# Kernel tuning notes

Measured on AMD Instinct MI355X. Metric: run time of the kernel, lower is better.

The kernel has to match this reference:

```python
import math
import jax
import jax.numpy as jnp
from jax import lax
import numpy as np

D_MODEL = 1024
BATCH = 16
SEQ = 256
DEPTH = 2
DEC_BATCH = 4
DEC_SEQ = 1024
PAST_LEN = 256

GRID_W = 64
D_MIX = 1024
Q_BLK = 128
ROPE_BASE = 10000.0
NORM_EPS = 1e-6
NEG_INF = -1e30
F32 = jnp.float32
W_A = 256
H_A = 4
N_A = 64
LORA_W = 64
LORA_A = 64
GN_EPS = 64e-5
W_B = 256
H_B = 4
KV_B = 2
G_B = 2
HD_B = 64
WINDOW = 128
W_C = 256
NB_C = 4
BS_C = 64
CONV_W = 4
C_RG = 8.0
W_D = 256
H_D = 4
DQ_D = 32
HD_D = 64

PROJ_SIZES = (W_A, W_A, W_A, LORA_W, LORA_A, W_A,
              H_B * HD_B, KV_B * HD_B, KV_B * HD_B, W_B,
              W_C, W_C,
              H_D * 2 * DQ_D, H_D * 2 * DQ_D, H_D * HD_D, W_D)
P_TOTAL = 3456


def split_cols(p):
    idx = np.cumsum(PROJ_SIZES)[:-1].tolist()
    return jnp.split(p, idx, axis=-1)


def rms_norm(x, g, eps=NORM_EPS):
    xf = x.astype(F32)
    y = xf * lax.rsqrt(jnp.mean(jnp.square(xf), -1, keepdims=True) + eps)
    return (y * g.astype(F32)).astype(x.dtype)


def grid_positions(n_tok):
    rows = n_tok // GRID_W
    row = jnp.repeat(jnp.arange(rows), GRID_W).astype(F32)
    col = jnp.tile(jnp.arange(GRID_W), rows).astype(F32)
    return row, col


def rope_1d(x, pos):
    d = x.shape[-1]
    inv = ROPE_BASE ** (-jnp.arange(0, d, 2, dtype=F32) / d)
    ang = pos[:, None] * inv[None]
    shape = (1, x.shape[1]) + (1,) * (x.ndim - 3) + (d // 2,)
    cos = jnp.cos(ang).reshape(shape)
    sin = jnp.sin(ang).reshape(shape)
    xf = x.astype(F32)
    x1, x2 = xf[..., :d // 2], xf[..., d // 2:]
    return jnp.concatenate([x1 * cos - x2 * sin, x1 * sin + x2 * cos], -1).astype(x.dtype)


def rope_2d(x, row, col):
    h = x.shape[-1] // 2
    return jnp.concatenate([rope_1d(x[..., :h], row), rope_1d(x[..., h:], col)], -1)


def over_query_blocks(fn, q):
    b, t = q.shape[:2]
    nb = t // Q_BLK
    qb = jnp.moveaxis(q.reshape((b, nb, Q_BLK) + q.shape[2:]), 1, 0)
    out = lax.map(lambda a: fn(a[0], a[1]), (jnp.arange(nb), qb))
    return jnp.moveaxis(out, 0, 1).reshape((b, t) + out.shape[3:])


def wkv7_scan(r, w, k, v, kk, a, s0, reverse):
    def step(s, inp):
        r_t, w_t, k_t, v_t, kk_t, a_t = inp
        sa = jnp.einsum('bhij,bhj->bhi', s, -kk_t)
        s = (s * w_t[:, :, None, :] + sa[..., None] * (kk_t * a_t)[:, :, None, :]
             + v_t[..., None] * k_t[:, :, None, :])
        return s, jnp.einsum('bhij,bhj->bhi', s, r_t)
    xs = tuple(jnp.moveaxis(z.astype(F32), 1, 0) for z in (r, w, k, v, kk, a))
    s_fin, y = lax.scan(step, s0.astype(F32), xs, reverse=reverse)
    return s_fin, jnp.moveaxis(y, 0, 1)


def rwkv_branch(r, k, v, wd, ad, lp, s0):
    b, t = r.shape[:2]
    heads = lambda z: z.reshape(b, t, H_A, N_A)
    kk = heads(k * lp['rwkv_k_k']).astype(F32)
    kk = kk * lax.rsqrt(jnp.sum(kk * kk, -1, keepdims=True) + 1e-12)
    wd_t = jnp.tanh(wd)
    ys, finals = [], []
    for d, rev in enumerate((False, True)):
        w_log = -jax.nn.softplus(-(lp['rwkv_w0'][d] + wd_t @ lp['rwkv_w_up'][d]).astype(F32)) - 0.5
        decay = jnp.exp(-jnp.exp(w_log))
        a = jax.nn.sigmoid((lp['rwkv_a0'][d] + ad @ lp['rwkv_a_up'][d]).astype(F32))
        k_d = k.astype(F32) * (1.0 + (a - 1.0) * lp['rwkv_k_a'].astype(F32))
        s_fin, y = wkv7_scan(heads(r), heads(decay), heads(k_d), heads(v), kk, heads(a), s0[:, d], rev)
        ys.append(y)
        finals.append(s_fin)
    y = ys[0] + ys[1]
    mu = jnp.mean(y, -1, keepdims=True)
    var = jnp.mean(jnp.square(y - mu), -1, keepdims=True)
    y = ((y - mu) * lax.rsqrt(var + GN_EPS)).reshape(b, t, W_A) * lp['rwkv_gn_g'].astype(F32) + lp['rwkv_gn_b'].astype(F32)
    bonus = jnp.sum(heads(r).astype(F32) * heads(k).astype(F32) * lp['rwkv_r_k'].astype(F32), -1, keepdims=True) * heads(v).astype(F32)
    y = y + bonus.reshape(b, t, W_A)
    return y.astype(r.dtype), jnp.stack(finals, 1)


def sink_gqa_block(qj, key_sets, sink):
    scale = HD_B ** -0.5
    logits = []
    for k, v, m in key_sets:
        s = jnp.einsum('bqhgd,bkhd->bhgqk', qj, k).astype(F32) * scale
        if m is not None:
            s = jnp.where(m, s, NEG_INF)
        logits.append(s)
    b, q = qj.shape[:2]
    sink_l = jnp.broadcast_to(sink.astype(F32).reshape(1, KV_B, G_B, 1, 1), (b, KV_B, G_B, q, 1))
    p = jax.nn.softmax(jnp.concatenate(logits + [sink_l], -1), -1)
    out, off = None, 0
    for k, v, m in key_sets:
        n = k.shape[1]
        o = jnp.einsum('bhgqk,bkhd->bqhgd', p[..., off:off + n].astype(v.dtype), v)
        out = o if out is None else out + o
        off += n
    return out


def window_latent(q, k, v, ck, cv, sink):
    t = q.shape[1]
    pad = ((0, 0), (Q_BLK, Q_BLK), (0, 0), (0, 0))
    kp = jnp.pad(k, pad)
    vp = jnp.pad(v, pad)

    def blk(j, qj):
        kj = lax.dynamic_slice_in_dim(kp, j * Q_BLK, 3 * Q_BLK, axis=1)
        vj = lax.dynamic_slice_in_dim(vp, j * Q_BLK, 3 * Q_BLK, axis=1)
        qpos = j * Q_BLK + jnp.arange(Q_BLK)
        kpos = (j - 1) * Q_BLK + jnp.arange(3 * Q_BLK)
        valid = (jnp.abs(kpos[None] - qpos[:, None]) <= WINDOW) & (kpos[None] >= 0) & (kpos[None] < t)
        return sink_gqa_block(qj, [(kj, vj, valid), (ck, cv, None)], sink)
    return over_query_blocks(blk, q)


def conv_centred(x, w, bias):
    t = x.shape[1]
    xp = jnp.pad(x, ((0, 0), (CONV_W // 2, CONV_W - 1 - CONV_W // 2), (0, 0)))
    y = bias + xp[:, 0:t] * w[0]
    for i in range(1, CONV_W):
        y = y + xp[:, i:i + t] * w[i]
    return y


def lin_combine(e1, e2):
    a1, b1 = e1
    a2, b2 = e2
    return a1 * a2, a2 * b1 + b2


def rglru_branch(x, lp, h0):
    b, t = x.shape[:2]
    x = conv_centred(x, lp['lru_conv_w'], lp['lru_conv_b'])
    xb = x.reshape(b, t, NB_C, BS_C)
    ys, finals = [], []
    for d, rev in enumerate((False, True)):
        gate_a = jax.nn.sigmoid((jnp.einsum('btnd,nde->btne', xb, lp['lru_wa'][d]).reshape(b, t, W_C) + lp['lru_ba'][d]).astype(F32))
        gate_x = jax.nn.sigmoid((jnp.einsum('btnd,nde->btne', xb, lp['lru_wx'][d]).reshape(b, t, W_C) + lp['lru_bx'][d]).astype(F32))
        log_a = -C_RG * gate_a * jax.nn.softplus(-lp['lru_lambda'][d].astype(F32))
        a = jnp.exp(log_a)
        u = jnp.sqrt(-jnp.expm1(2.0 * log_a)) * (gate_x * x.astype(F32))
        a_cum, h = lax.associative_scan(lin_combine, (a, u), reverse=rev, axis=1)
        h = h + a_cum * h0[:, d][:, None].astype(F32)
        ys.append(h)
        finals.append(h[:, 0] if rev else h[:, -1])
    return (ys[0] + ys[1]).astype(x.dtype), jnp.stack(finals, 1)


def diff_block(qj, key_sets, lam):
    s = jnp.concatenate([jnp.einsum('bqhmd,bkhmd->bhmqk', qj, k) for k, _ in key_sets], -1).astype(F32) * (DQ_D ** -0.5)
    p = jax.nn.softmax(s, -1)
    p = p[:, :, 0] - lam * p[:, :, 1]
    out, off = None, 0
    for k, v in key_sets:
        n = k.shape[1]
        o = jnp.einsum('bhqk,bkhd->bqhd', p[..., off:off + n].astype(v.dtype), v)
        out = o if out is None else out + o
        off += n
    return out


def diff_attend(q, key_sets, lp, lam_init):
    b, t = q.shape[:2]
    lq1, lk1, lq2, lk2 = lp['diff_lambda'].astype(F32)
    lam = jnp.exp(jnp.sum(lq1 * lk1)) - jnp.exp(jnp.sum(lq2 * lk2)) + lam_init
    y = over_query_blocks(lambda j, qj: diff_block(qj, key_sets, lam), q)
    y = rms_norm(y, lp['diff_subln_g']) * (1.0 - lam_init)
    return y.reshape(b, t, W_D)


def mixer(h, lp, lam_init, cache):
    b, t = h.shape[:2]
    (ar, ak, av, awd, aad, ag, bq, bk, bv, bg, cx, cg, dq, dk, dv, dg) = split_cols(h @ lp['w_in'])
    latent = cache is not None
    s0_a = cache['rwkv'] if latent else jnp.zeros((b, 2, H_A, N_A, N_A), F32)
    ya, st_a = rwkv_branch(ar, ak, av, awd, aad, lp, s0_a)
    bq = bq.reshape(b, t, KV_B, G_B, HD_B)
    bk = bk.reshape(b, t, KV_B, HD_B)
    bv = bv.reshape(b, t, KV_B, HD_B)
    dq = dq.reshape(b, t, H_D, 2, DQ_D)
    dk = dk.reshape(b, t, H_D, 2, DQ_D)
    dv = dv.reshape(b, t, H_D, HD_D)
    if latent:
        row, col = grid_positions(t)
        yb = window_latent(rope_2d(bq, row, col), rope_2d(bk, row, col), bv,
                           cache['win_k'], cache['win_v'], lp['win_sink'])
        yd = diff_attend(rope_2d(dq, row, col),
                         [(rope_2d(dk, row, col), dv), (cache['diff_k'], cache['diff_v'])], lp, lam_init)
    else:
        yb = over_query_blocks(lambda j, qj: sink_gqa_block(qj, [(bk, bv, None)], lp['win_sink']), bq)
        yd = diff_attend(dq, [(dk, dv)], lp, lam_init)
    h0_c = cache['lru'] if latent else jnp.zeros((b, 2, W_C), F32)
    yc, st_c = rglru_branch(cx, lp, h0_c)
    y = jnp.concatenate([ya * jax.nn.silu(ag), yb.reshape(b, t, W_B) * jax.nn.silu(bg),
                         yc * jax.nn.silu(cg), yd * jax.nn.silu(dg)], -1) @ lp['w_out']
    new_cache = None if latent else (bk, bv, dk, dv, st_a, st_c)
    return y, new_cache


def layer(x, cvec, lp, lam_init, cache):
    mod = jax.nn.silu(cvec) @ lp['w_mod'] + lp['b_mod']
    shift, scale, gate = jnp.split(mod[:, None, :], 3, -1)
    h = rms_norm(x, lp['g_pre']) * (1.0 + scale) + shift
    y, new_cache = mixer(h, lp, lam_init, cache)
    return x + gate * rms_norm(y, lp['g_post']), new_cache


def setup_inputs(seed: int = 0) -> dict:
    key = jax.random.key(seed)
    ks = iter(jax.random.split(key, 48))
    nrm = lambda shape, s=1.0: jax.random.normal(next(ks), shape, F32) * s
    L = DEPTH
    u = jax.random.uniform(next(ks), (L, 2, W_C), F32, 0.9, 0.999)
    sl = u ** (1.0 / C_RG)
    lru_lambda = jnp.log(sl) - jnp.log1p(-sl)
    rwkv_w0 = jax.random.uniform(next(ks), (L, 2, W_A), F32, -6.0, 1.0)
    return {
        'x_prompt': nrm((BATCH, SEQ, D_MODEL)),
# ... rest of the reference not shown
```

## Files before the change

### kernel.hip

```cpp
#include <hip/hip_runtime.h>
#include <cstdio>
#include <cstdint>

typedef unsigned short bf16_t;
typedef short bf16x8 __attribute__((ext_vector_type(8)));
typedef float f32x4 __attribute__((ext_vector_type(4)));
typedef unsigned u32x4 __attribute__((ext_vector_type(4)));
typedef unsigned u32x2 __attribute__((ext_vector_type(2)));
#define DI __device__ __forceinline__

#define O_YP 0
#define O_NWK 8388608
#define O_NWV 9437184
#define O_NDK 10485760
#define O_NDV 12582912
#define O_NSR 14680064
#define O_NSL 15728640

#define NTOK 8192
#define PW 3456

struct Params {
  const float *x_prompt, *x_sample, *c, *cwk, *cwv, *cdk, *cdv, *st_rwkv, *st_lru, *c_ctx, *w_mod, *b_mod, *g_pre, *g_post, *w_in, *w_out;
  const float *rw_w0, *rw_wup, *rw_a0, *rw_aup, *rw_kk, *rw_ka, *rw_rk, *rw_gng, *rw_gnb, *win_sink;
// ... 87 lines not shown
            asm volatile("s_waitcnt vmcnt(0)" ::: "memory");
            const unsigned og = xb_add(&bar[XB_TOP], 1u);
            const unsigned tg = og / nx;
            if (og + 1u == (tg + 1u) * nx) xb_add(&bar[XB_TOPGEN], 1u);
            else XB_SPIN(xb_ld(&bar[XB_TOPGEN]) == tg, bar);
            __builtin_amdgcn_fence(__ATOMIC_ACQUIRE, "agent");
            xb_add(&bar[XB_XGEN(bx)], 1u);
            asm volatile("s_waitcnt vmcnt(0)" ::: "memory");
        } else {
            XB_SPIN(xb_ld(&bar[XB_XGEN(bx)]) == gen, bar);
            __builtin_amdgcn_fence(__ATOMIC_ACQUIRE, "agent");
            asm volatile("s_waitcnt vmcnt(0)" ::: "memory");
        }
    }
    __syncthreads();
}

template <typename T> DI float ldval(const T* p);
template <> DI float ldval<float>(const float* p) { return *p; }
template <> DI float ldval<bf16_t>(const bf16_t* p) { return bf2f(*p); }
template <typename T>
DI void transpose_tile(const T* src, int src_ld, bf16_t* dst, int dst_ld, float* lds) {
  const int tid = tid_opaque();
  for (int i = 0; i < 16; ++i) { int r = (tid >> 6) + 4 * i, c = tid & 63; lds[r * 65 + c] = ldval<T>(src + (size_t)r * src_ld + c); }
  __syncthreads();
  for (int i = 0; i < 16; ++i) { int c = (tid >> 6) + 4 * i, r = tid & 63; dst[(size_t)c * dst_ld + r] = f2bf(lds[r * 65 + c]); }
  __syncthreads();
}

__device__ void phase_prologue(const Params& p, unsigned char* smem) {
  float* lds = (float*)smem;
  const int n0 = 1728, n1 = n0 + 512, n2 = n1 + 192, n3 = n2 + 64, n4 = n3 + 128, n5 = n4 + 192, n6 = n5 + 32, n7 = n6 + 32;
#pragma unroll 1
  for (int it = blockIdx.x; it < n7; it += gridDim.x) {
    const int tid = tid_opaque();
    if (it < n0) {
      int l = it / 864, r = it % 864, kt = r / 54, nt = r % 54;
      transpose_tile<float>(p.w_in + (size_t)l * 1024 * PW + (size_t)kt * 64 * PW + nt * 64, PW,
                            p.WINT + (size_t)l * PW * 1024 + (size_t)nt * 64 * 1024 + kt * 64, 1024, lds);
    } else if (it < n1) {
      int i2 = it - n0; int l = i2 / 256, r = i2 % 256, kt = r / 16, nt = r % 16;
      transpose_tile<float>(p.w_out + (size_t)l * 1024 * 1024 + (size_t)kt * 64 * 1024 + nt * 64, 1024,
                            p.WOUTT + (size_t)l * 1024 * 1024 + (size_t)nt * 64 * 1024 + kt * 64, 1024, lds);
    } else if (it < n2) {
      int i2 = it - n1; int l = i2 / 96, nb = (i2 % 96) * 32;
      float* sc = lds;
      float* red = lds + 5 * 1024;
      for (int i = tid; i < 5 * 1024; i += 256) { int v = i >> 10, k = i & 1023; float x = v == 0 ? p.c_ctx[k] : p.c[(v - 1) * 1024 + k]; sc[i] = siluf_(x); }
// ... 84 lines not shown
      }
    }
  }
}

template <int MODE>
__device__ void phase_gemm(const Params& p, int l, unsigned char* smem) {
  const bf16_t* A = p.H;
  const bf16_t* Bt = MODE == 0 ? p.WINT + (size_t)l * PW * 1024 : p.WOUTT + (size_t)l * 1024 * 1024;
  const int N = MODE == 0 ? PW : 1024, K = 1024;
  const int NTN = N / 128;
  bf16_t* As = (bf16_t*)smem; bf16_t* Bs = As + 128 * 64;
  const int xcd = blockIdx.x & 7, slot = blockIdx.x >> 3, nslot = (gridDim.x + 7 - xcd) >> 3;
  const int nx = (NTN - xcd + 7) >> 3;
#pragma unroll 1
  for (int j = slot; j < 64 * nx; j += nslot) {
    const int tid = tid_opaque(), lane = tid & 63, wave = tid >> 6, wm = wave >> 1, wn = wave & 1, r16 = lane & 15, quad = lane >> 4;
    const int tm = j / nx, tn = xcd + 8 * (j % nx), m0 = tm * 128, n0 = tn * 128;
    f32x4 acc[4][4];
#pragma unroll
    for (int i = 0; i < 4; ++i)
#pragma unroll
      for (int j = 0; j < 4; ++j) acc[i][j] = (f32x4){0.f, 0.f, 0.f, 0.f};
    u32x4 ra0[4], rb0[4], ra1[4], rb1[4];
    const int lrow = tid >> 3, lc8 = tid & 7;
    const bf16_t* ga = A + (size_t)(m0 + lrow) * K + lc8 * 8;
    const bf16_t* gb = Bt + (size_t)(n0 + lrow) * K + lc8 * 8;
    const int swz_w = (lc8 ^ ((lrow >> 1) & 7)) * 8, swz_r = (r16 >> 1) & 7;
    bf16_t* const sa_ = As + lrow * 64 + swz_w; bf16_t* const sb_ = Bs + lrow * 64 + swz_w;
#define G_LOAD(RA, RB, KT) { _Pragma("unroll") for (int i = 0; i < 4; ++i) { RA[i] = *(const u32x4*)(ga + (size_t)i * 32 * K + (KT) * 64); RB[i] = *(const u32x4*)(gb + (size_t)i * 32 * K + (KT) * 64); } }
#define G_STORE(RA, RB) { _Pragma("unroll") for (int i = 0; i < 4; ++i) { *(u32x4*)(sa_ + i * 32 * 64) = RA[i]; *(u32x4*)(sb_ + i * 32 * 64) = RB[i]; } }
#define G_COMPUTE() { _Pragma("unroll") for (int ks = 0; ks < 2; ++ks) { bf16x8 af[4], bfr[4]; \
      _Pragma("unroll") for (int i = 0; i < 4; ++i) { af[i] = *(const bf16x8*)(As + (wm * 64 + i * 16 + r16) * 64 + (((ks * 4 + quad) ^ swz_r) * 8)); bfr[i] = *(const bf16x8*)(Bs + (wn * 64 + i * 16 + r16) * 64 + (((ks * 4 + quad) ^ swz_r) * 8)); } \
      _Pragma("unroll") for (int mi = 0; mi < 4; ++mi) _Pragma("unroll") for (int ni = 0; ni < 4; ++ni) acc[mi][ni] = mfma16(bfr[ni], af[mi], acc[mi][ni]); } }
    G_LOAD(ra0, rb0, 0);
    G_STORE(ra0, rb0);
    G_LOAD(ra0, rb0, 1);
    __syncthreads();
#pragma unroll 1
    for (int kt = 0; kt < 16; kt += 2) {
      if (kt + 2 < 16) G_LOAD(ra1, rb1, kt + 2);
      __builtin_amdgcn_sched_barrier(0);
      G_COMPUTE();
      lds_barrier();
      G_STORE(ra0, rb0);
      lds_barrier();
      if (kt + 3 < 16) G_LOAD(ra0, rb0, kt + 3);
      __builtin_amdgcn_sched_barrier(0);
      G_COMPUTE();
      lds_barrier();
      if (kt + 2 < 16) { G_STORE(ra1, rb1); lds_barrier(); }
    }
#undef G_LOAD
#undef G_STORE
#undef G_COMPUTE
#pragma unroll
    for (int mi = 0; mi < 4; ++mi)
#pragma unroll
      for (int ni = 0; ni < 4; ++ni) {
        const int m = m0 + wm * 64 + mi * 16 + r16, n = n0 + wn * 64 + ni * 16 + quad * 4;
        const f32x4 v = acc[mi][ni];
        if (MODE == 0) {
          uint2 o; o.x = pack2(v[0], v[1]); o.y = pack2(v[2], v[3]);
          *(uint2*)(p.P + (size_t)m * PW + n) = o;
          if (m0 < 4096) {
            const int row = ((m >> 8) * 2 + l) * 256 + (m & 255);
            float* dst = nullptr;
            if (tn == 11) dst = p.out + O_NWK + (size_t)row * 128 + (n - 1408);
            else if (tn == 12) dst = p.out + O_NWV + (size_t)row * 128 + (n - 1536);
            else if (tn == 21 || tn == 22) dst = p.out + O_NDK + (size_t)row * 256 + (n - 2688);
            else if (tn == 23 || tn == 24) dst = p.out + O_NDV + (size_t)row * 256 + (n - 2944);
            if (dst) *(float4*)dst = (float4){v[0], v[1], v[2], v[3]};
          }
        } else {
// ... 15 lines not shown
  for (int ks = 0; ks < 2; ++ks) {
    float o[8]; unpack8(*(const u32x4*)(pr + 768 + ks * 32 + quad * 8), o);
#pragma unroll
    for (int j = 0; j < 8; ++j) o[j] = 1.0f - 2.0f * __builtin_amdgcn_rcpf(1.0f + __expf(2.0f * o[j]));
    wdf[ks] = pack8(o);
    adf[ks] = *(const bf16x8*)(pr + 832 + ks * 32 + quad * 8);
  }
  float kv[4][4];
#pragma unroll
  for (int ct = 0; ct < 4; ++ct) ld4bf(pr + 256 + h * 64 + ct * 16 + quad * 4, kv[ct]);
  const bf16_t* wt = p.RWT + (size_t)l * 4 * 256 * 64;
  float ss = 0.f;
#pragma unroll
  for (int ct = 0; ct < 4; ++ct) {
    const f32x4 kkc = *(const f32x4*)(p.rw_kk + l * 256 + h * 64 + ct * 16 + quad * 4);
#pragma unroll
    for (int r = 0; r < 4; ++r) { const float q = kv[ct][r] * kkc[r]; ss += q * q; }
  }
  ss += __shfl_xor(ss, 16); ss += __shfl_xor(ss, 32);
  const float rn = rsqrtf(ss + 1e-12f);
#pragma unroll
  for (int ct = 0; ct < 4; ++ct) {
    f32x4 acc[4];
#pragma unroll
    for (int mat = 0; mat < 4; ++mat) {
      f32x4 a = {0.f, 0.f, 0.f, 0.f};
#pragma unroll
      for (int ks = 0; ks < 2; ++ks) {
        const bf16x8 wf = *(const bf16x8*)(wt + ((size_t)mat * 256 + h * 64 + ct * 16 + r16) * 64 + ks * 32 + quad * 8);
        a = mfma16(wf, mat < 2 ? wdf[ks] : adf[ks], a);
      }
      acc[mat] = a;
    }
    const int c0 = h * 64 + ct * 16 + quad * 4;
    const f32x4 kkc = *(const f32x4*)(p.rw_kk + l * 256 + c0), kac = *(const f32x4*)(p.rw_ka + l * 256 + c0);
    const f32x4 w00 = *(const f32x4*)(p.rw_w0 + (l * 2 + 0) * 256 + c0), w01 = *(const f32x4*)(p.rw_w0 + (l * 2 + 1) * 256 + c0);
    const f32x4 a00 = *(const f32x4*)(p.rw_a0 + (l * 2 + 0) * 256 + c0), a01 = *(const f32x4*)(p.rw_a0 + (l * 2 + 1) * 256 + c0);
    f32x4 nkk, w0v, w1v, b0v, b1v, k0v, k1v;
#pragma unroll
    for (int r = 0; r < 4; ++r) {
      const float k = kv[ct][r];
      const float kkn = k * kkc[r] * rn;
      nkk[r] = -kkn;
#pragma unroll
      for (int d = 0; d < 2; ++d) {
        const float wl = (d ? w01[r] : w00[r]) + acc[d][r];
        const float w_log = -__logf(1.0f + __expf(-wl)) - 0.5f;
        const float decay = __expf(-__expf(w_log));
        const float a = fsigmoid((d ? a01[r] : a00[r]) + acc[2 + d][r]);
        const float kd = k * (1.f + (a - 1.f) * kac[r]);
        if (d) { w1v[r] = decay; b1v[r] = kkn * a; k1v[r] = kd; } else { w0v[r] = decay; b0v[r] = kkn * a; k0v[r] = kd; }
      }
    }
    const size_t o0 = (size_t)tok * 256 + c0, o1 = ((size_t)NTOK + tok) * 256 + c0;
    *(f32x4*)(p.NKK + o0) = nkk;
    *(f32x4*)(p.AW + o0) = w0v; *(f32x4*)(p.AW + o1) = w1v;
    *(f32x4*)(p.AB + o0) = b0v; *(f32x4*)(p.AB + o1) = b1v;
    *(f32x4*)(p.AKD + o0) = k0v; *(f32x4*)(p.AKD + o1) = k1v;
  }
}

#define LSCAN_STEP(A, H, CTRL) { \
    const float Ap = __builtin_bit_cast(float, __builtin_amdgcn_update_dpp(0x3f800000, __builtin_bit_cast(int, A), CTRL, 0xf, 0xf, false)); \
    const float Hp = __builtin_bit_cast(float, __builtin_amdgcn_update_dpp(0, __builtin_bit_cast(int, H), CTRL, 0xf, 0xf, true)); \
    H = A * Hp + H; A = A * Ap; }

__device__ void pre_lru(const Params& p, int l, int item) {
  const int tid = tid_opaque(), lane = tid & 63, n = tid >> 6, r16 = lane & 15, quad = lane >> 4;
  const int tok0 = item * 16;
  int T, sb, t0;
  if (tok0 < 4096) { T = 256; sb = tok0 & ~255; t0 = tok0 & 255; } else { T = 1024; sb = 4096 + ((tok0 - 4096) & ~1023); t0 = (tok0 - 4096) & 1023; }
  const int t = t0 + r16, tok = tok0 + r16;
  bf16x8 xf[2];
#pragma unroll
  for (int ks = 0; ks < 2; ++ks) {
    const int cb = n * 64 + ks * 32 + quad * 8;
    float o[8];
    { const f32x4 b0 = *(const f32x4*)(p.lru_cb + l * 256 + cb), b1 = *(const f32x4*)(p.lru_cb + l * 256 + cb + 4);
      o[0] = b0[0]; o[1] = b0[1]; o[2] = b0[2]; o[3] = b0[3]; o[4] = b1[0]; o[5] = b1[1]; o[6] = b1[2]; o[7] = b1[3]; }
#pragma unroll
    for (int i = 0; i < 4; ++i) {
      const int tt = t - 2 + i;
      u32x4 xr = {0u, 0u, 0u, 0u};
      if (tt >= 0 && tt < T) xr = *(const u32x4*)(p.P + (size_t)(sb + tt) * PW + 1920 + cb);
      float x[8]; unpack8(xr, x);
      const f32x4 w0 = *(const f32x4*)(p.lru_cw + (l * 4 + i) * 256 + cb), w1 = *(const f32x4*)(p.lru_cw + (l * 4 + i) * 256 + cb + 4);
      o[0] += w0[0] * x[0]; o[1] += w0[1] * x[1]; o[2] += w0[2] * x[2]; o[3] += w0[3] * x[3];
      o[4] += w1[0] * x[4]; o[5] += w1[1] * x[5]; o[6] += w1[2] * x[6]; o[7] += w1[3] * x[7];
    }
    xf[ks] = pack8(o);
  }
  float xc[4][4];
#pragma unroll
  for (int et = 0; et < 4; ++et) {
    const int c0 = n * 64 + et * 16 + quad * 4;
    const f32x4 b = *(const f32x4*)(p.lru_cb + l * 256 + c0);
    float o[4] = {b[0], b[1], b[2], b[3]};
#pragma unroll
    for (int i = 0; i < 4; ++i) {
      const int tt = t - 2 + i;
      u32x2 xr = {0u, 0u};
      if (tt >= 0 && tt < T) xr = *(const u32x2*)(p.P + (size_t)(sb + tt) * PW + 1920 + c0);
      const f32x4 w = *(const f32x4*)(p.lru_cw + (l * 4 + i) * 256 + c0);
      o[0] += w[0] * bflo(xr.x); o[1] += w[1] * bfhi(xr.x); o[2] += w[2] * bflo(xr.y); o[3] += w[3] * bfhi(xr.y);
    }
    xc[et][0] = o[0]; xc[et][1] = o[1]; xc[et][2] = o[2]; xc[et][3] = o[3];
  }
#pragma unroll
  for (int et = 0; et < 4; ++et) {
    f32x4 acc[4];
#pragma unroll
    for (int mat = 0; mat < 4; ++mat) {
      f32x4 a = {0.f, 0.f, 0.f, 0.f};
#pragma unroll
      for (int ks = 0; ks < 2; ++ks) {
        const bf16x8 wf = *(const bf16x8*)(p.LWT + ((size_t)((l * 4 + mat) * 4 + n) * 64 + et * 16 + r16) * 64 + ks * 32 + quad * 8);
        a = mfma16(wf, xf[ks], a);
      }
      acc[mat] = a;
    }
    const int c0 = n * 64 + et * 16 + quad * 4;
    const f32x4 ba0 = *(const f32x4*)(p.lru_ba + (l * 2 + 0) * 256 + c0), ba1 = *(const f32x4*)(p.lru_ba + (l * 2 + 1) * 256 + c0);
    const f32x4 bx0 = *(const f32x4*)(p.lru_bx + (l * 2 + 0) * 256 + c0), bx1 = *(const f32x4*)(p.lru_bx + (l * 2 + 1) * 256 + c0);
    const f32x4 lm0 = *(const f32x4*)(p.lru_lam + (l * 2 + 0) * 256 + c0), lm1 = *(const f32x4*)(p.lru_lam + (l * 2 + 1) * 256 + c0);
    f32x4 A0, H0, A1, H1;
#pragma unroll
    for (int r = 0; r < 4; ++r) {
      const float x = xc[et][r];
#pragma unroll
      for (int d = 0; d < 2; ++d) {
        const float ga = fsigmoid(acc[d][r] + (d ? ba1[r] : ba0[r]));
        const float gx = fsigmoid(acc[2 + d][r] + (d ? bx1[r] : bx0[r]));
        const float sp = softplusf_(-(d ? lm1[r] : lm0[r]));
        const float log_a = -8.0f * ga * sp;
        float a = __expf(log_a);
        const float x2 = 2.0f * log_a;
        const float om = x2 > -0.05f ? -(x2 * (1.0f + x2 * (0.5f + x2 * (0.16666667f + x2 * 0.041666667f)))) : 1.0f - __expf(x2);
        float u = __fsqrt_rn(om) * (gx * x);
        if (d == 0) { LSCAN_STEP(a, u, 0x111) LSCAN_STEP(a, u, 0x112) LSCAN_STEP(a, u, 0x114) LSCAN_STEP(a, u, 0x118) A0[r] = a; H0[r] = u; }
        else        { LSCAN_STEP(a, u, 0x101) LSCAN_STEP(a, u, 0x102) LSCAN_STEP(a, u, 0x104) LSCAN_STEP(a, u, 0x108) A1[r] = a; H1[r] = u; }
      }
    }
    const size_t o0 = (size_t)tok * 256 + c0, o1 = ((size_t)NTOK + tok) * 256 + c0;
    *(f32x4*)(p.LA + o0) = A0; *(f32x4*)(p.LU + o0) = H0;
    *(f32x4*)(p.LA + o1) = A1; *(f32x4*)(p.LU + o1) = H1;
  }
}

__device__ void pre_rope(const Params& p, int item) {
  const int tid = tid_opaque();
  const int ts0 = item * 16;
#pragma unroll 1
  for (int pp = tid; pp < 448; pp += 256) {
    int scol, d1, d2, half, i, dstride; bf16_t* dst; float inv;
    if (pp < 192) {
      int q = pp < 128 ? pp : pp - 128; int vec = q >> 5, pi = q & 31; half = pi >> 4; i = pi & 15;
// ... 27 lines not shown
  for (int it = blockIdx.x; it < n4; it += gridDim.x) {
    if (it < n0) pre_rwkv(p, l, it);
    else if (it < n1) pre_lru(p, l, it - n0);
    else if (it < n2) pre_rope(p, it - n1);
    else if (it < n3) {
      int i2 = it - n2; int tt = i2 >> 1, ct = i2 & 1; int tok0 = tt * 64;
      int T, sb; if (tok0 < 4096) { T = 256; sb = tok0 & ~255; } else { T = 1024; sb = 4096 + ((tok0 - 4096) & ~1023); }
      transpose_tile<bf16_t>(p.P + (size_t)tok0 * PW + 1536 + ct * 64, PW, p.VBT + (size_t)sb * 128 + (size_t)(ct * 64) * T + (tok0 - sb), T, (float*)smem);
    } else {
      int i2 = it - n3; int tt = i2 >> 2, ct = i2 & 3; int tok0 = tt * 64;
      int T, sb; if (tok0 < 4096) { T = 256; sb = tok0 & ~255; } else { T = 1024; sb = 4096 + ((tok0 - 4096) & ~1023); }
      transpose_tile<bf16_t>(p.P + (size_t)tok0 * PW + 2944 + ct * 64, PW, p.VDT + (size_t)sb * 256 + (size_t)(ct * 64) * T + (tok0 - sb), T, (float*)smem);
    }
  }
}

template <int LR> DI float group_sum(float v) {
  v += __builtin_bit_cast(float, __builtin_amdgcn_update_dpp(0, __builtin_bit_cast(int, v), 0xB1, 0xf, 0xf, true));
  v += __builtin_bit_cast(float, __builtin_amdgcn_update_dpp(0, __builtin_bit_cast(int, v), 0x4E, 0xf, 0xf, true));
  if (LR >= 8) v += __builtin_bit_cast(float, __builtin_amdgcn_update_dpp(0, __builtin_bit_cast(int, v), 0x141, 0xf, 0xf, true));
  if (LR >= 16) v += __builtin_bit_cast(float, __builtin_amdgcn_update_dpp(0, __builtin_bit_cast(int, v), 0x140, 0xf, 0xf, true));
  return v;
}
template <int E>
__device__ void rwkv_chain(const Params& p, int l, int chain, int part, unsigned char* smem) {
  constexpr int LR = 64 / E, NM = E / 4;
  const int tid = tid_opaque(), lane = tid & 63, wave = tid >> 6;
  int seq, d, h;
  if (chain < 32) { seq = 16 + (chain >> 3); d = (chain >> 2) & 1; h = chain & 3; }
  else { int c2 = chain - 32; seq = c2 >> 3; d = (c2 >> 2) & 1; h = c2 & 3; }
  const int T = seq < 16 ? 256 : 1024, tokb = seq < 16 ? seq * 256 : 4096 + (seq - 16) * 1024;
  const int g = lane % LR, rl = lane / LR, i = part * 4 * E + wave * E + rl;
  float S[E];
  if (seq >= 16) {
    const float* s0 = p.st_rwkv + ((((size_t)(seq - 16) * 2 + l) * 2 + d) * 4 + h) * 4096 + i * 64;
#pragma unroll
    for (int m = 0; m < NM; ++m) { f32x4 t = *(const f32x4*)(s0 + 4 * (g + LR * m)); S[4 * m] = t[0]; S[4 * m + 1] = t[1]; S[4 * m + 2] = t[2]; S[4 * m + 3] = t[3]; }
  } else {
#pragma unroll
    for (int j = 0; j < E; ++j) S[j] = 0.f;
  }
  float* buf = (float*)smem;
  const int lvec = (tid >> 4) & 3, lc4 = tid & 15, ls = tid >> 6;
  const float* fsrc = (lvec == 0 ? p.NKK : lvec == 1 ? p.AW + (size_t)d * NTOK * 256 : lvec == 2 ? p.AB + (size_t)d * NTOK * 256 : p.AKD + (size_t)d * NTOK * 256) + h * 64 + lc4 * 4;
  const int bs = tid >> 4, bvec = (tid >> 3) & 1, bc8 = tid & 7;
  const bf16_t* bsrc = p.P + (bvec ? 512 : 0) + h * 64 + bc8 * 8;
  f32x4 rf[4]; u32x4 rb;
  const int nch = T / 16;
  auto gload = [&](int ck) {
#pragma unroll
    for (int i4 = 0; i4 < 4; ++i4) { int step = ck * 16 + ls + 4 * i4; int t = d ? T - 1 - step : step; rf[i4] = *(const f32x4*)(fsrc + (size_t)(tokb + t) * 256); }
    { int step = ck * 16 + bs; int t = d ? T - 1 - step : step; rb = *(const u32x4*)(bsrc + (size_t)(tokb + t) * PW); }
  };
  auto sstore = [&](int bi) {
    float* b = buf + bi * 16 * 384;
#pragma unroll
    for (int i4 = 0; i4 < 4; ++i4) *(f32x4*)(b + (ls + 4 * i4) * 384 + lvec * 64 + lc4 * 4) = rf[i4];
    float* q = b + bs * 384 + (4 + bvec) * 64 + bc8 * 8;
    *(f32x4*)q = (f32x4){bflo(rb.x), bfhi(rb.x), bflo(rb.y), bfhi(rb.y)};
    *(f32x4*)(q + 4) = (f32x4){bflo(rb.z), bfhi(rb.z), bflo(rb.w), bfhi(rb.w)};
  };
  gload(0); sstore(0); __syncthreads();
  float* yout = p.YA + ((size_t)d * NTOK + tokb) * 256 + h * 64 + i;
  constexpr int NY = 16 / LR;
#pragma unroll 1
  for (int ck = 0; ck < nch; ++ck) {
    if (ck + 1 < nch) gload(ck + 1);
    const float* cb = buf + (ck & 1) * 16 * 384;
    float yk[NY];
#pragma unroll
    for (int q = 0; q < NY; ++q) yk[q] = 0.f;
#pragma unroll 4
    for (int s = 0; s < 16; ++s) {
      const float* ob = cb + s * 384;
      f32x4 nk[NM], ww[NM], bb[NM], kk[NM], rr[NM];
#pragma unroll
      for (int m = 0; m < NM; ++m) {
        const int off = 4 * (g + LR * m);
        nk[m] = *(const f32x4*)(ob + off); ww[m] = *(const f32x4*)(ob + 64 + off); bb[m] = *(const f32x4*)(ob + 128 + off);
        kk[m] = *(const f32x4*)(ob + 192 + off); rr[m] = *(const f32x4*)(ob + 256 + off);
      }
      const float vi = ob[320 + i];
      float sa = 0.f;
#pragma unroll
      for (int m = 0; m < NM; ++m) sa += (S[4 * m] * nk[m][0] + S[4 * m + 1] * nk[m][1]) + (S[4 * m + 2] * nk[m][2] + S[4 * m + 3] * nk[m][3]);
      sa = group_sum<LR>(sa);
      float y = 0.f;
#pragma unroll
      for (int m = 0; m < NM; ++m) {
#pragma unroll
        for (int e = 0; e < 4; ++e) S[4 * m + e] = S[4 * m + e] * ww[m][e] + (sa * bb[m][e] + vi * kk[m][e]);
        y += (S[4 * m] * rr[m][0] + S[4 * m + 1] * rr[m][1]) + (S[4 * m + 2] * rr[m][2] + S[4 * m + 3] * rr[m][3]);
      }
      y = group_sum<LR>(y);
#pragma unroll
      for (int q = 0; q < NY; ++q) yk[q] = (s == q * LR + g) ? y : yk[q];
    }
#pragma unroll
    for (int q = 0; q < NY; ++q) { const int step = ck * 16 + q * LR + g; const int t = d ? T - 1 - step : step; yout[(size_t)t * 256] = yk[q]; }
    if (ck + 1 < nch) sstore((ck + 1) & 1);
    __syncthreads();
  }
  if (seq < 16) {
    float* so = p.out + O_NSR + ((((size_t)seq * 2 + l) * 2 + d) * 4 + h) * 4096 + i * 64;
#pragma unroll
    for (int m = 0; m < NM; ++m) *(f32x4*)(so + 4 * (g + LR * m)) = (f32x4){S[4 * m], S[4 * m + 1], S[4 * m + 2], S[4 * m + 3]};
  }
}

__device__ void lru_scan(const Params& p, int l, int item) {
  const int c = tid_opaque();
  int seq, d;
  if (item < 8) { seq = 16 + (item >> 1); d = item & 1; } else { seq = (item - 8) >> 1; d = item & 1; }
  const int T = seq < 16 ? 256 : 1024, tokb = seq < 16 ? seq * 256 : 4096 + (seq - 16) * 1024;
  const int NC = T >> 4;
  float h = seq >= 16 ? p.st_lru[(((seq - 16) * 2 + l) * 2 + d) * 256 + c] : 0.f;
  const float* la = p.LA + (size_t)d * NTOK * 256 + c; const float* lu = p.LU + (size_t)d * NTOK * 256 + c;
  float* lc = p.LC + (size_t)d * 512 * 256 + (size_t)(tokb >> 4) * 256 + c;
  for (int k0 = 0; k0 < NC; k0 += 8) {
    float a[8], u[8];
#pragma unroll
    for (int q = 0; q < 8; ++q) { const int k = d ? NC - 1 - (k0 + q) : k0 + q; const size_t idx = (size_t)(tokb + k * 16 + (d ? 0 : 15)) * 256; a[q] = la[idx]; u[q] = lu[idx]; }
#pragma unroll
    for (int q = 0; q < 8; ++q) { const int k = d ? NC - 1 - (k0 + q) : k0 + q; lc[(size_t)k * 256] = h; h = a[q] * h + u[q]; }
  }
  if (seq < 16) p.out[O_NSL + ((seq * 2 + l) * 2 + d) * 256 + c] = h;
}

template <bool DIFF>
DI void attn_keytile(const bf16_t* Kp, int kstride, const bf16_t* Vtp, int vstride, const bf16x8 (&qf)[2], float scale_log2,
                     bool masked, int kpos0, int qpos, float (&m)[2], float (&lsum)[2], f32x4 (&o)[2][4], int lane) {
  const int r16 = lane & 15, quad = lane >> 4;
  constexpr int NS = DIFF ? 2 : 1;
  f32x4 sc[NS][4];
  const f32x4 z4 = {0.f, 0.f, 0.f, 0.f};
  bf16x8 kf0[4], kf1[4], vfr[4][2];
#pragma unroll
  for (int kt = 0; kt < 4; ++kt) {
    const int s = kt >> 1, u = kt & 1;
    const int key = 32 * s + 8 * (r16 >> 2) + 4 * u + (r16 & 3);
    const bf16_t* kr = Kp + (size_t)key * kstride + quad * 8;
    kf0[kt] = *(const bf16x8*)kr; kf1[kt] = *(const bf16x8*)(kr + 32);
  }
  if (!DIFF) {
#pragma unroll
    for (int dt = 0; dt < 4; ++dt)
#pragma unroll
      for (int s = 0; s < 2; ++s) vfr[dt][s] = *(const bf16x8*)(Vtp + (size_t)(dt * 16 + r16) * vstride + 32 * s + 8 * quad);
  }
#pragma unroll
  for (int kt = 0; kt < 4; ++kt) {
    const bf16x8 k0 = kf0[kt], k1 = kf1[kt];
    if (!DIFF) { sc[0][kt] = mfma16(k0, qf[0], z4); sc[0][kt] = mfma16(k1, qf[1], sc[0][kt]); }
    else { sc[0][kt] = mfma16(k0, qf[0], z4); sc[NS - 1][kt] = mfma16(k1, qf[1], z4); }
  }
  bf16x8 pf[NS][2];
#pragma unroll
  for (int st = 0; st < NS; ++st) {
    float mx = -3.0e38f;
#pragma unroll
    for (int kt = 0; kt < 4; ++kt)
#pragma unroll
      for (int r = 0; r < 4; ++r) {
        float x = sc[st][kt][r] * scale_log2;
        if (masked) { const int kp = kpos0 + 32 * (kt >> 1) + 8 * quad + 4 * (kt & 1) + r; const int dd = kp - qpos; if (dd > 128 || dd < -128) x = -1.0e30f; }
        sc[st][kt][r] = x; mx = fmaxf(mx, x);
      }
    mx = fmaxf(mx, __shfl_xor(mx, 16)); mx = fmaxf(mx, __shfl_xor(mx, 32));
    const float mnew = fmaxf(m[st], mx);
    const float alpha = exp2f(m[st] - mnew);
    m[st] = mnew;
    float ps = 0.f;
#pragma unroll
    for (int kt = 0; kt < 4; ++kt)
#pragma unroll
      for (int r = 0; r < 4; ++r) { const float e = exp2f(sc[st][kt][r] - mnew); sc[st][kt][r] = e; ps += e; }
    lsum[st] = lsum[st] * alpha + ps;
#pragma unroll
    for (int dt = 0; dt < 4; ++dt) o[st][dt] *= alpha;
#pragma unroll
    for (int s = 0; s < 2; ++s) {
      bf16x8 t;
#pragma unroll
      for (int j = 0; j < 8; ++j) t[j] = (short)f2bf(sc[st][2 * s + (j >> 2)][j & 3]);
      pf[st][s] = t;
    }
  }
#pragma unroll
  for (int dt = 0; dt < 4; ++dt)
#pragma unroll
    for (int s = 0; s < 2; ++s) {
      const bf16x8 vf = DIFF ? *(const bf16x8*)(Vtp + (size_t)(dt * 16 + r16) * vstride + 32 * s + 8 * quad) : vfr[dt][s];
#pragma unroll
      for (int st = 0; st < NS; ++st) o[st][dt] = mfma16(vf, pf[st][s], o[st][dt]);
    }
}

template <bool DIFF>
__device__ void attn_item(const Params& p, int l, bool sample, int sq  , int h, int qt) {
  const int tid = tid_opaque();
  const int lane = tid & 63, wave = tid >> 6, r16 = lane & 15, quad = lane >> 4;
  const int T = sample ? 1024 : 256;
  const int tokb = sample ? 4096 + sq * 1024 : sq * 256;
  const int q0 = qt * 64 + wave * 16;
  const int qpos = q0 + r16;
  const int kvh = DIFF ? h : (h >> 1);
  bf16x8 qf[2];
// ... 256 lines not shown
```

Before: 1.036 ms.

## Retune GEMM pipeline, software-pipeline RWKV chain, hoist weight loads, cheaper softplus

Several independent changes land together. The GEMM main loop drops from a two-stage register double-buffer to a single-stage one, which reduces register pressure at the cost of less latency hiding. The RWKV recurrence now uses packed float2 math with next-step LDS operand prefetch, a two-chunk global/LDS double buffer and raised wave priority. In the RWKV and LRU projections, weight fragment loads are hoisted ahead of the MFMAs. The LRU conv output is reused from the existing fragment computation, which removes a second conv pass. A series-approximated softplus is added, the differential-attention key loads are split to lower live registers, and the transpose loops get unroll pragmas.

```diff
diff --git a/kernel.hip b/kernel.hip
--- a/kernel.hip
+++ b/kernel.hip
@@ -133,8 +133,10 @@
 template <typename T>
 DI void transpose_tile(const T* src, int src_ld, bf16_t* dst, int dst_ld, float* lds) {
   const int tid = tid_opaque();
+#pragma unroll 8
   for (int i = 0; i < 16; ++i) { int r = (tid >> 6) + 4 * i, c = tid & 63; lds[r * 65 + c] = ldval<T>(src + (size_t)r * src_ld + c); }
   __syncthreads();
+#pragma unroll 4
   for (int i = 0; i < 16; ++i) { int c = (tid >> 6) + 4 * i, r = tid & 63; dst[(size_t)c * dst_ld + r] = f2bf(lds[r * 65 + c]); }
   __syncthreads();
 }
@@ -265,7 +267,7 @@
     for (int i = 0; i < 4; ++i)
 #pragma unroll
       for (int j = 0; j < 4; ++j) acc[i][j] = (f32x4){0.f, 0.f, 0.f, 0.f};
-    u32x4 ra0[4], rb0[4], ra1[4], rb1[4];
+    u32x4 ra0[4], rb0[4];
     const int lrow = tid >> 3, lc8 = tid & 7;
     const bf16_t* ga = A + (size_t)(m0 + lrow) * K + lc8 * 8;
     const bf16_t* gb = Bt + (size_t)(n0 + lrow) * K + lc8 * 8;
@@ -278,21 +280,14 @@
       _Pragma("unroll") for (int mi = 0; mi < 4; ++mi) _Pragma("unroll") for (int ni = 0; ni < 4; ++ni) acc[mi][ni] = mfma16(bfr[ni], af[mi], acc[mi][ni]); } }
     G_LOAD(ra0, rb0, 0);
     G_STORE(ra0, rb0);
-    G_LOAD(ra0, rb0, 1);
     __syncthreads();
 #pragma unroll 1
-    for (int kt = 0; kt < 16; kt += 2) {
-      if (kt + 2 < 16) G_LOAD(ra1, rb1, kt + 2);
+    for (int kt = 0; kt < 16; ++kt) {
+      if (kt + 1 < 16) G_LOAD(ra0, rb0, kt + 1);
       __builtin_amdgcn_sched_barrier(0);
       G_COMPUTE();
       lds_barrier();
-      G_STORE(ra0, rb0);
-      lds_barrier();
-      if (kt + 3 < 16) G_LOAD(ra0, rb0, kt + 3);
-      __builtin_amdgcn_sched_barrier(0);
-      G_COMPUTE();
-      lds_barrier();
-      if (kt + 2 < 16) { G_STORE(ra1, rb1); lds_barrier(); }
+      if (kt + 1 < 16) { G_STORE(ra0, rb0); lds_barrier(); }
     }
 #undef G_LOAD
 #undef G_STORE
@@ -354,20 +349,23 @@
 #pragma unroll
   for (int ct = 0; ct < 4; ++ct) {
     f32x4 acc[4];
-#pragma unroll
-    for (int mat = 0; mat < 4; ++mat) {
-      f32x4 a = {0.f, 0.f, 0.f, 0.f};
-#pragma unroll
-      for (int ks = 0; ks < 2; ++ks) {
-        const bf16x8 wf = *(const bf16x8*)(wt + ((size_t)mat * 256 + h * 64 + ct * 16 + r16) * 64 + ks * 32 + quad * 8);
-        a = mfma16(wf, mat < 2 ? wdf[ks] : adf[ks], a);
-      }
-      acc[mat] = a;
-    }
     const int c0 = h * 64 + ct * 16 + quad * 4;
+    bf16x8 wfr[4][2];
+#pragma unroll
+    for (int mat = 0; mat < 4; ++mat)
+#pragma unroll
+      for (int ks = 0; ks < 2; ++ks) wfr[mat][ks] = *(const bf16x8*)(wt + ((size_t)mat * 256 + h * 64 + ct * 16 + r16) * 64 + ks * 32 + quad * 8);
     const f32x4 kkc = *(const f32x4*)(p.rw_kk + l * 256 + c0), kac = *(const f32x4*)(p.rw_ka + l * 256 + c0);
     const f32x4 w00 = *(const f32x4*)(p.rw_w0 + (l * 2 + 0) * 256 + c0), w01 = *(const f32x4*)(p.rw_w0 + (l * 2 + 1) * 256 + c0);
     const f32x4 a00 = *(const f32x4*)(p.rw_a0 + (l * 2 + 0) * 256 + c0), a01 = *(const f32x4*)(p.rw_a0 + (l * 2 + 1) * 256 + c0);
+    __builtin_amdgcn_sched_barrier(0);
+#pragma unroll
+    for (int mat = 0; mat < 4; ++mat) {
+      f32x4 a = {0.f, 0.f, 0.f, 0.f};
+#pragma unroll
+      for (int ks = 0; ks < 2; ++ks) a = mfma16(wfr[mat][ks], mat < 2 ? wdf[ks] : adf[ks], a);
+      acc[mat] = a;
+    }
     f32x4 nkk, w0v, w1v, b0v, b1v, k0v, k1v;
 #pragma unroll
     for (int r = 0; r < 4; ++r) {
@@ -404,6 +402,7 @@
   if (tok0 < 4096) { T = 256; sb = tok0 & ~255; t0 = tok0 & 255; } else { T = 1024; sb = 4096 + ((tok0 - 4096) & ~1023); t0 = (tok0 - 4096) & 1023; }
   const int t = t0 + r16, tok = tok0 + r16;
   bf16x8 xf[2];
+  float xo[2][8];
 #pragma unroll
   for (int ks = 0; ks < 2; ++ks) {
     const int cb = n * 64 + ks * 32 + quad * 8;
@@ -421,49 +420,40 @@
       o[4] += w1[0] * x[4]; o[5] += w1[1] * x[5]; o[6] += w1[2] * x[6]; o[7] += w1[3] * x[7];
     }
     xf[ks] = pack8(o);
-  }
-  float xc[4][4];
-#pragma unroll
-  for (int et = 0; et < 4; ++et) {
-    const int c0 = n * 64 + et * 16 + quad * 4;
-    const f32x4 b = *(const f32x4*)(p.lru_cb + l * 256 + c0);
-    float o[4] = {b[0], b[1], b[2], b[3]};
-#pragma unroll
-    for (int i = 0; i < 4; ++i) {
-      const int tt = t - 2 + i;
-      u32x2 xr = {0u, 0u};
-      if (tt >= 0 && tt < T) xr = *(const u32x2*)(p.P + (size_t)(sb + tt) * PW + 1920 + c0);
-      const f32x4 w = *(const f32x4*)(p.lru_cw + (l * 4 + i) * 256 + c0);
-      o[0] += w[0] * bflo(xr.x); o[1] += w[1] * bfhi(xr.x); o[2] += w[2] * bflo(xr.y); o[3] += w[3] * bfhi(xr.y);
-    }
-    xc[et][0] = o[0]; xc[et][1] = o[1]; xc[et][2] = o[2]; xc[et][3] = o[3];
+#pragma unroll
+    for (int j = 0; j < 8; ++j) xo[ks][j] = o[j];
   }
 #pragma unroll
   for (int et = 0; et < 4; ++et) {
     f32x4 acc[4];
-#pragma unroll
-    for (int mat = 0; mat < 4; ++mat) {
-      f32x4 a = {0.f, 0.f, 0.f, 0.f};
-#pragma unroll
-      for (int ks = 0; ks < 2; ++ks) {
-        const bf16x8 wf = *(const bf16x8*)(p.LWT + ((size_t)((l * 4 + mat) * 4 + n) * 64 + et * 16 + r16) * 64 + ks * 32 + quad * 8);
-        a = mfma16(wf, xf[ks], a);
-      }
-      acc[mat] = a;
-    }
-    const int c0 = n * 64 + et * 16 + quad * 4;
+    const int c0 = n * 64 + (et >> 1) * 32 + quad * 8 + (et & 1) * 4;
+    const int erow = (et >> 1) * 32 + (r16 >> 2) * 8 + (et & 1) * 4 + (r16 & 3);
+    bf16x8 wfr[4][2];
+#pragma unroll
+    for (int mat = 0; mat < 4; ++mat)
+#pragma unroll
+      for (int ks = 0; ks < 2; ++ks) wfr[mat][ks] = *(const bf16x8*)(p.LWT + ((size_t)((l * 4 + mat) * 4 + n) * 64 + erow) * 64 + ks * 32 + quad * 8);
     const f32x4 ba0 = *(const f32x4*)(p.lru_ba + (l * 2 + 0) * 256 + c0), ba1 = *(const f32x4*)(p.lru_ba + (l * 2 + 1) * 256 + c0);
     const f32x4 bx0 = *(const f32x4*)(p.lru_bx + (l * 2 + 0) * 256 + c0), bx1 = *(const f32x4*)(p.lru_bx + (l * 2 + 1) * 256 + c0);
     const f32x4 lm0 = *(const f32x4*)(p.lru_lam + (l * 2 + 0) * 256 + c0), lm1 = *(const f32x4*)(p.lru_lam + (l * 2 + 1) * 256 + c0);
+    __builtin_amdgcn_sched_barrier(0);
+#pragma unroll
+    for (int mat = 0; mat < 4; ++mat) {
+      f32x4 a = {0.f, 0.f, 0.f, 0.f};
+#pragma unroll
+      for (int ks = 0; ks < 2; ++ks) a = mfma16(wfr[mat][ks], xf[ks], a);
+      acc[mat] = a;
+    }
     f32x4 A0, H0, A1, H1;
 #pragma unroll
     for (int r = 0; r < 4; ++r) {
-      const float x = xc[et][r];
+      const float x = xo[et >> 1][(et & 1) * 4 + r];
 #pragma unroll
       for (int d = 0; d < 2; ++d) {
         const float ga = fsigmoid(acc[d][r] + (d ? ba1[r] : ba0[r]));
         const float gx = fsigmoid(acc[2 + d][r] + (d ? bx1[r] : bx0[r]));
-        const float sp = softplusf_(-(d ? lm1[r] : lm0[r]));
+        const float e_ = __expf(-(d ? lm1[r] : lm0[r]));
+        const float sp = e_ < 0.05f ? e_ * (1.0f - e_ * (0.5f - e_ * (0.33333334f - 0.25f * e_))) : __logf(1.0f + e_);
         const float log_a = -8.0f * ga * sp;
         float a = __expf(log_a);
         const float x2 = 2.0f * log_a;
@@ -537,6 +527,35 @@
   if (LR >= 16) v += __builtin_bit_cast(float, __builtin_amdgcn_update_dpp(0, __builtin_bit_cast(int, v), 0x140, 0xf, 0xf, true));
   return v;
 }
+typedef float f32x2 __attribute__((ext_vector_type(2)));
+template <int E> struct RwOps { f32x4 nk[E / 4], ww[E / 4], bb[E / 4], kk[E / 4], rr[E / 4]; float vi; };
+template <int E> DI void rw_load(const float* ob, int g, int i, RwOps<E>& o) {
+  constexpr int LR = 64 / E, NM = E / 4;
+#pragma unroll
+  for (int m = 0; m < NM; ++m) {
+    const int off = 4 * (g + LR * m);
+    o.nk[m] = *(const f32x4*)(ob + off); o.ww[m] = *(const f32x4*)(ob + 64 + off); o.bb[m] = *(const f32x4*)(ob + 128 + off);
+    o.kk[m] = *(const f32x4*)(ob + 192 + off); o.rr[m] = *(const f32x4*)(ob + 256 + off);
+  }
+  o.vi = ob[320 + i];
+}
+template <int E> DI float rw_step(f32x2 (&S)[E / 2], const RwOps<E>& o) {
+  constexpr int LR = 64 / E, NM = E / 4;
+  f32x2 p2 = S[0] * o.nk[0].xy;
+  p2 = S[1] * o.nk[0].zw + p2;
+#pragma unroll
+  for (int m = 1; m < NM; ++m) { p2 = S[2 * m] * o.nk[m].xy + p2; p2 = S[2 * m + 1] * o.nk[m].zw + p2; }
+  const float sa = group_sum<LR>(p2.x + p2.y);
+  const f32x2 sa2 = {sa, sa}, v2 = {o.vi, o.vi};
+  f32x2 y2 = {0.f, 0.f};
+#pragma unroll
+  for (int m = 0; m < NM; ++m) {
+    S[2 * m] = S[2 * m] * o.ww[m].xy + (sa2 * o.bb[m].xy + v2 * o.kk[m].xy);
+    S[2 * m + 1] = S[2 * m + 1] * o.ww[m].zw + (sa2 * o.bb[m].zw + v2 * o.kk[m].zw);
+    y2 = S[2 * m] * o.rr[m].xy + y2; y2 = S[2 * m + 1] * o.rr[m].zw + y2;
+  }
+  return group_sum<LR>(y2.x + y2.y);
+}
 template <int E>
 __device__ void rwkv_chain(const Params& p, int l, int chain, int part, unsigned char* smem) {
   constexpr int LR = 64 / E, NM = E / 4;
@@ -546,80 +565,73 @@
   else { int c2 = chain - 32; seq = c2 >> 3; d = (c2 >> 2) & 1; h = c2 & 3; }
   const int T = seq < 16 ? 256 : 1024, tokb = seq < 16 ? seq * 256 : 4096 + (seq - 16) * 1024;
   const int g = lane % LR, rl = lane / LR, i = part * 4 * E + wave * E + rl;
-  float S[E];
+  f32x2 S[E / 2];
   if (seq >= 16) {
     const float* s0 = p.st_rwkv + ((((size_t)(seq - 16) * 2 + l) * 2 + d) * 4 + h) * 4096 + i * 64;
 #pragma unroll
-    for (int m = 0; m < NM; ++m) { f32x4 t = *(const f32x4*)(s0 + 4 * (g + LR * m)); S[4 * m] = t[0]; S[4 * m + 1] = t[1]; S[4 * m + 2] = t[2]; S[4 * m + 3] = t[3]; }
+    for (int m = 0; m < NM; ++m) { f32x4 t = *(const f32x4*)(s0 + 4 * (g + LR * m)); S[2 * m] = t.xy; S[2 * m + 1] = t.zw; }
   } else {
 #pragma unroll
-    for (int j = 0; j < E; ++j) S[j] = 0.f;
+    for (int j = 0; j < E / 2; ++j) S[j] = (f32x2){0.f, 0.f};
   }
   float* buf = (float*)smem;
   const int lvec = (tid >> 4) & 3, lc4 = tid & 15, ls = tid >> 6;
   const float* fsrc = (lvec == 0 ? p.NKK : lvec == 1 ? p.AW + (size_t)d * NTOK * 256 : lvec == 2 ? p.AB + (size_t)d * NTOK * 256 : p.AKD + (size_t)d * NTOK * 256) + h * 64 + lc4 * 4;
   const int bs = tid >> 4, bvec = (tid >> 3) & 1, bc8 = tid & 7;
   const bf16_t* bsrc = p.P + (bvec ? 512 : 0) + h * 64 + bc8 * 8;
-  f32x4 rf[4]; u32x4 rb;
+  f32x4 rfA[4], rfB[4]; u32x4 rbA, rbB;
   const int nch = T / 16;
-  auto gload = [&](int ck) {
-#pragma unroll
-    for (int i4 = 0; i4 < 4; ++i4) { int step = ck * 16 + ls + 4 * i4; int t = d ? T - 1 - step : step; rf[i4] = *(const f32x4*)(fsrc + (size_t)(tokb + t) * 256); }
-    { int step = ck * 16 + bs; int t = d ? T - 1 - step : step; rb = *(const u32x4*)(bsrc + (size_t)(tokb + t) * PW); }
-  };
-  auto sstore = [&](int bi) {
-    float* b = buf + bi * 16 * 384;
-#pragma unroll
-    for (int i4 = 0; i4 < 4; ++i4) *(f32x4*)(b + (ls + 4 * i4) * 384 + lvec * 64 + lc4 * 4) = rf[i4];
-    float* q = b + bs * 384 + (4 + bvec) * 64 + bc8 * 8;
-    *(f32x4*)q = (f32x4){bflo(rb.x), bfhi(rb.x), bflo(rb.y), bfhi(rb.y)};
-    *(f32x4*)(q + 4) = (f32x4){bflo(rb.z), bfhi(rb.z), bflo(rb.w), bfhi(rb.w)};
-  };
-  gload(0); sstore(0); __syncthreads();
+#define RW_GLOAD(RF, RB, CK) { _Pragma("unroll") for (int i4 = 0; i4 < 4; ++i4) { int step = (CK) * 16 + ls + 4 * i4; int t = d ? T - 1 - step : step; RF[i4] = *(const f32x4*)(fsrc + (size_t)(tokb + t) * 256); } \
+    { int step = (CK) * 16 + bs; int t = d ? T - 1 - step : step; RB = *(const u32x4*)(bsrc + (size_t)(tokb + t) * PW); } }
+#define RW_SSTORE(RF, RB, BI) { float* b_ = buf + (BI) * 16 * 384; \
+    _Pragma("unroll") for (int i4 = 0; i4 < 4; ++i4) *(f32x4*)(b_ + (ls + 4 * i4) * 384 + lvec * 64 + lc4 * 4) = RF[i4]; \
+    float* q_ = b_ + bs * 384 + (4 + bvec) * 64 + bc8 * 8; \
+    *(f32x4*)q_ = (f32x4){bflo(RB.x), bfhi(RB.x), bflo(RB.y), bfhi(RB.y)}; \
+    *(f32x4*)(q_ + 4) = (f32x4){bflo(RB.z), bfhi(RB.z), bflo(RB.w), bfhi(RB.w)}; }
   float* yout = p.YA + ((size_t)d * NTOK + tokb) * 256 + h * 64 + i;
   constexpr int NY = 16 / LR;
-#pragma unroll 1
-  for (int ck = 0; ck < nch; ++ck) {
-    if (ck + 1 < nch) gload(ck + 1);
+  auto compute = [&](int ck) {
     const float* cb = buf + (ck & 1) * 16 * 384;
     float yk[NY];
 #pragma unroll
     for (int q = 0; q < NY; ++q) yk[q] = 0.f;
-#pragma unroll 4
-    for (int s = 0; s < 16; ++s) {
-      const float* ob = cb + s * 384;
-      f32x4 nk[NM], ww[NM], bb[NM], kk[NM], rr[NM];
-#pragma unroll
-      for (int m = 0; m < NM; ++m) {
-        const int off = 4 * (g + LR * m);
-        nk[m] = *(const f32x4*)(ob + off); ww[m] = *(const f32x4*)(ob + 64 + off); bb[m] = *(const f32x4*)(ob + 128 + off);
-        kk[m] = *(const f32x4*)(ob + 192 + off); rr[m] = *(const f32x4*)(ob + 256 + off);
-      }
-      const float vi = ob[320 + i];
-      float sa = 0.f;
-#pragma unroll
-      for (int m = 0; m < NM; ++m) sa += (S[4 * m] * nk[m][0] + S[4 * m + 1] * nk[m][1]) + (S[4 * m + 2] * nk[m][2] + S[4 * m + 3] * nk[m][3]);
-      sa = group_sum<LR>(sa);
-      float y = 0.f;
-#pragma unroll
-      for (int m = 0; m < NM; ++m) {
-#pragma unroll
-        for (int e = 0; e < 4; ++e) S[4 * m + e] = S[4 * m + e] * ww[m][e] + (sa * bb[m][e] + vi * kk[m][e]);
-        y += (S[4 * m] * rr[m][0] + S[4 * m + 1] * rr[m][1]) + (S[4 * m + 2] * rr[m][2] + S[4 * m + 3] * rr[m][3]);
-      }
-      y = group_sum<LR>(y);
-#pragma unroll
-      for (int q = 0; q < NY; ++q) yk[q] = (s == q * LR + g) ? y : yk[q];
+    RwOps<E> oa, ob2;
+    rw_load<E>(cb, g, i, oa);
+#pragma unroll 1
+    for (int s = 0; s < 16; s += 2) {
+      rw_load<E>(cb + (s + 1) * 384, g, i, ob2);
+      const float y0 = rw_step<E>(S, oa);
+#pragma unroll
+      for (int q = 0; q < NY; ++q) yk[q] = (s == q * LR + g) ? y0 : yk[q];
+      if (s + 2 < 16) rw_load<E>(cb + (s + 2) * 384, g, i, oa);
+      const float y1 = rw_step<E>(S, ob2);
+#pragma unroll
+      for (int q = 0; q < NY; ++q) yk[q] = (s + 1 == q * LR + g) ? y1 : yk[q];
     }
 #pragma unroll
     for (int q = 0; q < NY; ++q) { const int step = ck * 16 + q * LR + g; const int t = d ? T - 1 - step : step; yout[(size_t)t * 256] = yk[q]; }
-    if (ck + 1 < nch) sstore((ck + 1) & 1);
-    __syncthreads();
-  }
+  };
+  __builtin_amdgcn_s_setprio(2);
+  RW_GLOAD(rfA, rbA, 0); RW_SSTORE(rfA, rbA, 0); RW_GLOAD(rfA, rbA, 1); RW_GLOAD(rfB, rbB, 2);
+  __syncthreads();
+#pragma unroll 1
+  for (int ck = 0; ck < nch; ck += 2) {
+    compute(ck);
+    RW_SSTORE(rfA, rbA, 1);
+    if (ck + 3 < nch) RW_GLOAD(rfA, rbA, ck + 3);
+    lds_barrier();
+    compute(ck + 1);
+    if (ck + 2 < nch) RW_SSTORE(rfB, rbB, 0);
+    if (ck + 4 < nch) RW_GLOAD(rfB, rbB, ck + 4);
+    lds_barrier();
+  }
+  __builtin_amdgcn_s_setprio(0);
+#undef RW_GLOAD
+#undef RW_SSTORE
   if (seq < 16) {
     float* so = p.out + O_NSR + ((((size_t)seq * 2 + l) * 2 + d) * 4 + h) * 4096 + i * 64;
 #pragma unroll
-    for (int m = 0; m < NM; ++m) *(f32x4*)(so + 4 * (g + LR * m)) = (f32x4){S[4 * m], S[4 * m + 1], S[4 * m + 2], S[4 * m + 3]};
+    for (int m = 0; m < NM; ++m) *(f32x4*)(so + 4 * (g + LR * m)) = (f32x4){S[2 * m].x, S[2 * m].y, S[2 * m + 1].x, S[2 * m + 1].y};
   }
 }
 
@@ -647,15 +659,13 @@
                      bool masked, int kpos0, int qpos, float (&m)[2], float (&lsum)[2], f32x4 (&o)[2][4], int lane) {
   const int r16 = lane & 15, quad = lane >> 4;
   constexpr int NS = DIFF ? 2 : 1;
-  f32x4 sc[NS][4];
   const f32x4 z4 = {0.f, 0.f, 0.f, 0.f};
   bf16x8 kf0[4], kf1[4], vfr[4][2];
+  const bf16_t* krow = Kp + (size_t)(8 * (r16 >> 2) + (r16 & 3)) * kstride + quad * 8;
 #pragma unroll
   for (int kt = 0; kt < 4; ++kt) {
-    const int s = kt >> 1, u = kt & 1;
-    const int key = 32 * s + 8 * (r16 >> 2) + 4 * u + (r16 & 3);
-    const bf16_t* kr = Kp + (size_t)key * kstride + quad * 8;
-    kf0[kt] = *(const bf16x8*)kr; kf1[kt] = *(const bf16x8*)(kr + 32);
+    const bf16_t* kr = krow + (size_t)(32 * (kt >> 1) + 4 * (kt & 1)) * kstride;
+    kf0[kt] = *(const bf16x8*)kr; if (!DIFF) kf1[kt] = *(const bf16x8*)(kr + 32);
   }
   if (!DIFF) {
 #pragma unroll
@@ -663,23 +673,27 @@
 #pragma unroll
       for (int s = 0; s < 2; ++s) vfr[dt][s] = *(const bf16x8*)(Vtp + (size_t)(dt * 16 + r16) * vstride + 32 * s + 8 * quad);
   }
-#pragma unroll
-  for (int kt = 0; kt < 4; ++kt) {
-    const bf16x8 k0 = kf0[kt], k1 = kf1[kt];
-    if (!DIFF) { sc[0][kt] = mfma16(k0, qf[0], z4); sc[0][kt] = mfma16(k1, qf[1], sc[0][kt]); }
-    else { sc[0][kt] = mfma16(k0, qf[0], z4); sc[NS - 1][kt] = mfma16(k1, qf[1], z4); }
-  }
   bf16x8 pf[NS][2];
 #pragma unroll
   for (int st = 0; st < NS; ++st) {
+    f32x4 sc[4];
+#pragma unroll
+    for (int kt = 0; kt < 4; ++kt) {
+      if (!DIFF) { sc[kt] = mfma16(kf0[kt], qf[0], z4); sc[kt] = mfma16(kf1[kt], qf[1], sc[kt]); }
+      else sc[kt] = mfma16(kf0[kt], qf[st], z4);
+    }
+    if (DIFF && st == 0) {
+#pragma unroll
+      for (int kt = 0; kt < 4; ++kt) kf0[kt] = *(const bf16x8*)(krow + (size_t)(32 * (kt >> 1) + 4 * (kt & 1)) * kstride + 32);
+    }
     float mx = -3.0e38f;
 #pragma unroll
     for (int kt = 0; kt < 4; ++kt)
 #pragma unroll
       for (int r = 0; r < 4; ++r) {
-        float x = sc[st][kt][r] * scale_log2;
+        float x = sc[kt][r] * scale_log2;
         if (masked) { const int kp = kpos0 + 32 * (kt >> 1) + 8 * quad + 4 * (kt & 1) + r; const int dd = kp - qpos; if (dd > 128 || dd < -128) x = -1.0e30f; }
-        sc[st][kt][r] = x; mx = fmaxf(mx, x);
+        sc[kt][r] = x; mx = fmaxf(mx, x);
       }
     mx = fmaxf(mx, __shfl_xor(mx, 16)); mx = fmaxf(mx, __shfl_xor(mx, 32));
     const float mnew = fmaxf(m[st], mx);
@@ -689,7 +703,7 @@
 #pragma unroll
     for (int kt = 0; kt < 4; ++kt)
 #pragma unroll
-      for (int r = 0; r < 4; ++r) { const float e = exp2f(sc[st][kt][r] - mnew); sc[st][kt][r] = e; ps += e; }
+      for (int r = 0; r < 4; ++r) { const float e = exp2f(sc[kt][r] - mnew); sc[kt][r] = e; ps += e; }
     lsum[st] = lsum[st] * alpha + ps;
 #pragma unroll
     for (int dt = 0; dt < 4; ++dt) o[st][dt] *= alpha;
@@ -697,7 +711,7 @@
     for (int s = 0; s < 2; ++s) {
       bf16x8 t;
 #pragma unroll
-      for (int j = 0; j < 8; ++j) t[j] = (short)f2bf(sc[st][2 * s + (j >> 2)][j & 3]);
+      for (int j = 0; j < 8; ++j) t[j] = (short)f2bf(sc[2 * s + (j >> 2)][j & 3]);
       pf[st][s] = t;
     }
   }
```

New measurement: 937.6 us. 9.5% less time.
